# Kernel optimization log

Measured on AMD Instinct MI355X. Metric: run time of the kernel, lower is better.

The kernel has to match this reference:

```python
import math
import jax, jax.numpy as jnp
from jax import lax
import numpy as np

D_MODEL = 1024
BATCH = 2
SEQ = 8192
DEPTH = 4

N_MEM = 256
N_A_LAYERS = DEPTH // 2
N_B_LAYERS = DEPTH - N_A_LAYERS
QBLOCK = 128

TOK_HEADS = 12
HEAD_DIM = 64
MEM_HEADS = 4
MEM_HEAD_DIM = 64
TOK_WIDTH = TOK_HEADS * HEAD_DIM
MEM_WIDTH = MEM_HEADS * MEM_HEAD_DIM
MIX_WIDTH = TOK_WIDTH + MEM_WIDTH

MLA_Q_RANK = 256
MLA_KV_RANK = 128
MLA_NOPE = 64
MLA_ROPE = 32
MLA_V = HEAD_DIM
ROPE_THETA = 10000.0
MLA_IN = MLA_Q_RANK + MLA_KV_RANK + MLA_ROPE + MEM_WIDTH

NSA_GROUPS = 2
NSA_HPG = TOK_HEADS // NSA_GROUPS
NSA_BRANCHES = 3
CMP_LEN = 32
CMP_STRIDE = 16
CMP_HIDDEN = 256
SEL_LEN = 64
SEL_TOPK = 16
WINDOW = 512
NSA_IN = TOK_WIDTH + TOK_HEADS * NSA_BRANCHES + MEM_WIDTH
NSA_KV = NSA_BRANCHES * 2 * NSA_GROUPS * HEAD_DIM

D_FF = 2816

DN_ALPHA = (2 * DEPTH) ** 0.25
DN_BETA = (8 * DEPTH) ** -0.25

LN_EPS = 1e-5
RMS_EPS = 1e-6
NEG = -1e30
FORCE_BONUS = 1e4


def layer_norm(x, g, b):
    xf = x.astype(jnp.float32)
    mu = jnp.mean(xf, -1, keepdims=True)
    var = jnp.mean(jnp.square(xf - mu), -1, keepdims=True)
    return ((xf - mu) * lax.rsqrt(var + LN_EPS) * g + b).astype(x.dtype)


def rms_norm(x, g):
    xf = x.astype(jnp.float32)
    return (xf * lax.rsqrt(jnp.mean(xf * xf, -1, keepdims=True) + RMS_EPS) * g).astype(x.dtype)


def masked_softmax(s, mask, axis=-1):
    s = jnp.where(mask, s.astype(jnp.float32), NEG)
    m = jnp.max(s, axis=axis, keepdims=True)
    e = jnp.exp(s - m) * mask
    return e / jnp.maximum(jnp.sum(e, axis=axis, keepdims=True), 1e-30)


def swiglu(x, w_gu, w_down):
    g, u = jnp.split(x @ w_gu, 2, axis=-1)
    return (jax.nn.silu(g) * u) @ w_down


def rope(x, pos):
    half = x.shape[-1] // 2
    freq = ROPE_THETA ** (-jnp.arange(half, dtype=jnp.float32) / half)
    ang = pos.astype(jnp.float32)[:, None] * freq[None, :]
    cos, sin = jnp.cos(ang), jnp.sin(ang)
    x1, x2 = x[..., :half], x[..., half:]
    return jnp.concatenate([x1 * cos - x2 * sin, x2 * cos + x1 * sin], -1).astype(x.dtype)


def alibi_slopes(n):
    def pow2(k):
        start = 2.0 ** (-8.0 / k)
        return [start ** (i + 1) for i in range(k)]
    if math.log2(n).is_integer():
        s = pow2(n)
    else:
        c = 2 ** math.floor(math.log2(n))
        s = pow2(c) + pow2(2 * c)[0::2][: n - c]
    return np.asarray(s, np.float32)


def memory_attention(q_mem, mem, w_mem_kv):
    B, T, _ = q_mem.shape
    M = mem.shape[1]
    k, v = jnp.split(mem @ w_mem_kv, 2, axis=-1)
    q = q_mem.reshape(B, T, MEM_HEADS, MEM_HEAD_DIM)
    k = k.reshape(B, M, MEM_HEADS, MEM_HEAD_DIM)
    v = v.reshape(B, M, MEM_HEADS, MEM_HEAD_DIM)
    s = jnp.einsum('bthd,bmhd->bhtm', q, k).astype(jnp.float32) * (MEM_HEAD_DIM ** -0.5)
    p = jax.nn.softmax(s, axis=-1).astype(v.dtype)
    return jnp.einsum('bhtm,bmhd->bthd', p, v).reshape(B, T, MEM_WIDTH)


def mla_mix(x, w_in, q_norm_g, kv_norm_g, w_uq, w_ukv, pos):
    B, T, _ = x.shape
    H = TOK_HEADS
    c_q, c_kv, k_r, q_mem = jnp.split(
        x @ w_in, [MLA_Q_RANK, MLA_Q_RANK + MLA_KV_RANK, MLA_Q_RANK + MLA_KV_RANK + MLA_ROPE], axis=-1)
    q = (rms_norm(c_q, q_norm_g) @ w_uq).reshape(B, T, H, MLA_NOPE + MLA_ROPE).transpose(0, 2, 1, 3)
    q = jnp.concatenate([q[..., :MLA_NOPE], rope(q[..., MLA_NOPE:], pos)], -1)
    kv = (rms_norm(c_kv, kv_norm_g) @ w_ukv).reshape(B, T, H, MLA_NOPE + MLA_V).transpose(0, 2, 1, 3)
    k_nope, v = kv[..., :MLA_NOPE], kv[..., MLA_NOPE:]
    k_r = rope(k_r, pos)
    k = jnp.concatenate([k_nope, jnp.broadcast_to(k_r[:, None], (B, H, T, MLA_ROPE))], -1)
    scale = (MLA_NOPE + MLA_ROPE) ** -0.5
    key_pos = jnp.arange(T)

    def block(c):
        t0 = c * QBLOCK
        tq = t0 + jnp.arange(QBLOCK)
        qb = lax.dynamic_slice_in_dim(q, t0, QBLOCK, axis=2)
        s = jnp.einsum('bhqd,bhkd->bhqk', qb, k) * scale
        p = masked_softmax(s, key_pos[None, :] <= tq[:, None]).astype(v.dtype)
        return jnp.einsum('bhqk,bhkd->bqhd', p, v)

    o = lax.map(block, jnp.arange(T // QBLOCK))
    o = o.transpose(1, 0, 2, 3, 4).reshape(B, T, TOK_WIDTH)
    return o, q_mem


def nsa_shared_kv(h, w_kv, cmp_pos, cmp_w1, cmp_b1, cmp_w2):
    B, T, _ = h.shape
    G = NSA_GROUPS
    kv = (h @ w_kv).reshape(B, T, NSA_BRANCHES, 2, G, HEAD_DIM).transpose(2, 3, 0, 4, 1, 5)
    n_cmp = (T - CMP_LEN) // CMP_STRIDE + 1
    idx = np.arange(n_cmp)[:, None] * CMP_STRIDE + np.arange(CMP_LEN)[None, :]

    def compress(z, j):
        blocks = z[:, :, idx] + cmp_pos[j]
        flat = blocks.reshape(B, G, n_cmp, CMP_LEN * HEAD_DIM)
        return jax.nn.gelu(flat @ cmp_w1[j] + cmp_b1[j]) @ cmp_w2[j]

    kc = compress(kv[0, 0], 0)
    vc = compress(kv[0, 1], 1)
    n_sel = T // SEL_LEN
    ks = kv[1, 0].reshape(B, G, n_sel, SEL_LEN, HEAD_DIM)
    vs = kv[1, 1].reshape(B, G, n_sel, SEL_LEN, HEAD_DIM)
    pad = ((0, 0), (0, 0), (WINDOW, 0), (0, 0))
    kw_pad = jnp.pad(kv[2, 0], pad)
    vw_pad = jnp.pad(kv[2, 1], pad)
    return kc, vc, ks, vs, kw_pad, vw_pad


def nsa_mix(x, w_in, kc, vc, ks, vs, kw_pad, vw_pad, slopes):
    B, T, _ = x.shape
    G, HPG = NSA_GROUPS, NSA_HPG
    q, gates, q_mem = jnp.split(x @ w_in, [TOK_WIDTH, TOK_WIDTH + TOK_HEADS * NSA_BRANCHES], axis=-1)
    q = q.reshape(B, T, G, HPG, HEAD_DIM).transpose(0, 2, 3, 1, 4)
    gates = jax.nn.sigmoid(gates.reshape(B, T, G, HPG, NSA_BRANCHES).transpose(0, 2, 3, 1, 4))
    m = slopes.reshape(G, HPG)[None, :, :, None, None]
    n_cmp = kc.shape[2]
    n_sel = ks.shape[2]
    topk = min(SEL_TOPK, n_sel)
    cmp_start = np.arange(n_cmp) * CMP_STRIDE
    cmp_end = jnp.asarray(cmp_start + CMP_LEN - 1)
    cmp_center = jnp.asarray(cmp_start + (CMP_LEN - 1) * 0.5, dtype=jnp.float32)
    sel_start = np.arange(n_sel) * SEL_LEN
    overlap = np.clip(np.minimum(cmp_start[:, None] + CMP_LEN, sel_start[None, :] + SEL_LEN)
                      - np.maximum(cmp_start[:, None], sel_start[None, :]), 0, None)
    agg = jnp.asarray(overlap / CMP_LEN, dtype=jnp.float32)
    blk = jnp.arange(n_sel)
    scale = HEAD_DIM ** -0.5
    gather = jax.vmap(jax.vmap(lambda blocks, i: blocks[i]))

    def block(c):
        t0 = c * QBLOCK
        tq = t0 + jnp.arange(QBLOCK)
        qb = lax.dynamic_slice_in_dim(q, t0, QBLOCK, axis=3)
        gb = lax.dynamic_slice_in_dim(gates, t0, QBLOCK, axis=3)
        dist_c = tq[:, None].astype(jnp.float32) - cmp_center[None, :]
        s_c = jnp.einsum('bghqd,bgnd->bghqn', qb, kc) * scale - m * dist_c
        p_c = masked_softmax(s_c, cmp_end[None, :] <= tq[:, None])
        o_c = jnp.einsum('bghqn,bgnd->bghqd', p_c.astype(vc.dtype), vc)
        imp = jnp.einsum('bghqn,nj->bgqj', p_c, agg)
        cur = tq // SEL_LEN
        forced = (blk[None] == 0) | (blk[None] == cur[:, None]) | (blk[None] == cur[:, None] - 1)
        imp = jnp.where(forced, imp + FORCE_BONUS, imp)
        imp = jnp.where(blk[None] * SEL_LEN <= tq[:, None], imp, NEG)
        _, sel = lax.top_k(imp, topk)
        k_sel = gather(ks, sel)
        v_sel = gather(vs, sel)
        pos_s = sel[..., None] * SEL_LEN + jnp.arange(SEL_LEN)
        dist_s = (tq[None, None, :, None, None] - pos_s)[:, :, None]
        s_s = jnp.einsum('bghqd,bgqkld->bghqkl', qb, k_sel) * scale - m[..., None] * dist_s
        p_s = masked_softmax(s_s, dist_s >= 0, axis=(-2, -1))
        o_s = jnp.einsum('bghqkl,bgqkld->bghqd', p_s.astype(v_sel.dtype), v_sel)
        kw = lax.dynamic_slice_in_dim(kw_pad, t0, WINDOW + QBLOCK, axis=2)
        vw = lax.dynamic_slice_in_dim(vw_pad, t0, WINDOW + QBLOCK, axis=2)
        pos_w = t0 - WINDOW + jnp.arange(WINDOW + QBLOCK)
        dist_w = tq[:, None] - pos_w[None, :]
        mask_w = (dist_w >= 0) & (dist_w < WINDOW) & (pos_w[None, :] >= 0)
        s_w = jnp.einsum('bghqd,bgkd->bghqk', qb, kw) * scale - m * dist_w
        p_w = masked_softmax(s_w, mask_w)
        o_w = jnp.einsum('bghqk,bgkd->bghqd', p_w.astype(vw.dtype), vw)
        o = gb[..., 0:1] * o_c + gb[..., 1:2] * o_s + gb[..., 2:3] * o_w
        return o.transpose(0, 3, 1, 2, 4).reshape(B, QBLOCK, TOK_WIDTH)

    o = lax.map(block, jnp.arange(T // QBLOCK))
    o = o.transpose(1, 0, 2, 3).reshape(B, T, TOK_WIDTH)
    return o, q_mem


def setup_inputs(seed: int = 0) -> dict:
    key = jax.random.key(seed)
    ks = jax.random.split(key, 20)

    def nrm(k, shape, fan_in, gain=1.0):
        return jax.random.normal(k, shape, jnp.float32) * (gain * fan_in ** -0.5)

    def gain(k, shape):
        return 1.0 + 0.02 * jax.random.normal(k, shape, jnp.float32)

    return {
        "x": jax.random.normal(ks[0], (BATCH, SEQ, D_MODEL), jnp.float32),
        "mem": jax.random.normal(ks[1], (BATCH, N_MEM, D_MODEL), jnp.float32),
        "ln_g": gain(ks[2], (DEPTH, 3, D_MODEL)),
        "ln_b": 0.02 * jax.random.normal(ks[3], (DEPTH, 3, D_MODEL), jnp.float32),
        "ffn_w_gu": nrm(ks[4], (DEPTH, 2, D_MODEL, 2 * D_FF), D_MODEL),
        "ffn_w_down": nrm(ks[5], (DEPTH, 2, D_FF, D_MODEL), D_FF, DN_BETA),
        "w_mem_kv": nrm(ks[6], (DEPTH, D_MODEL, 2 * MEM_WIDTH), D_MODEL),
        "w_out": nrm(ks[7], (DEPTH, MIX_WIDTH, D_MODEL), MIX_WIDTH, DN_BETA),
        "mla_w_in": nrm(ks[8], (N_A_LAYERS, D_MODEL, MLA_IN), D_MODEL),
        "mla_q_norm_g": gain(ks[9], (N_A_LAYERS, MLA_Q_RANK)),
        "mla_kv_norm_g": gain(ks[10], (N_A_LAYERS, MLA_KV_RANK)),
        "mla_w_uq": nrm(ks[11], (N_A_LAYERS, MLA_Q_RANK, TOK_HEADS * (MLA_NOPE + MLA_ROPE)), MLA_Q_RANK),
        "mla_w_ukv": nrm(ks[12], (N_A_LAYERS, MLA_KV_RANK, TOK_HEADS * (MLA_NOPE + MLA_V)), MLA_KV_RANK),
        "nsa_w_in": nrm(ks[13], (N_B_LAYERS, D_MODEL, NSA_IN), D_MODEL),
        "nsa_w_kv": nrm(ks[14], (D_MODEL, NSA_KV), D_MODEL),
        "cmp_pos": 0.1 * jax.random.normal(ks[15], (2, CMP_LEN, HEAD_DIM), jnp.float32),
        "cmp_w1": nrm(ks[16], (2, CMP_LEN * HEAD_DIM, CMP_HIDDEN), CMP_LEN * HEAD_DIM),
        "cmp_b1": 0.02 * jax.random.normal(ks[17], (2, CMP_HIDDEN), jnp.float32),
        "cmp_w2": nrm(ks[18], (2, CMP_HIDDEN, HEAD_DIM), CMP_HIDDEN),
    }
# ... rest of the reference not shown
```

## Files before the change

kernel.hip:

```cpp
#include <hip/hip_runtime.h>
#include <hip/hip_cooperative_groups.h>
#include <cstdio>
#include <cstdint>
namespace cg = cooperative_groups;
#ifndef ABL_SEL
#define ABL_SEL 1.f
#endif
#ifndef ABL_CMP
#define ABL_CMP 1.f
#endif
#ifndef ABL_WIN
#define ABL_WIN 1.f
#endif
#ifndef ABL_MEM
#define ABL_MEM 1.f
#endif
#ifndef ABL_MLA
#define ABL_MLA 1.f
#endif
namespace pg8 {
#define PG8_LAS __attribute__((address_space(3)))
typedef unsigned short bf16_t;
typedef short bf16x8 __attribute__((ext_vector_type(8)));
typedef float f32x4 __attribute__((ext_vector_type(4)));
typedef unsigned u32x4 __attribute__((ext_vector_type(4)));
constexpr int BM = 256, BK = 64, HALF = 128, HTB = HALF * BK * 2  , STAGE_BYTES = 8 * HTB, NXCD = 8, WGM = 8;

__host__ __device__ __forceinline__ int lds_byte(int r, int c) { const int st = (r >> 4) * 2 + (c >> 5), rr = r & 15, cc = c & 31, ob = rr * 64 + cc * 2; return st * 1024 + (ob ^ (((ob >> 9) & 1) << 5)); }
__host__ __device__ __forceinline__ void stage_rc(int b, int& R, int& C) { const int st = b / 1024, sb = b % 1024, swz = sb ^ (((sb >> 9) & 1) << 5); R = (st >> 1) * 16 + swz / 64; C = (st & 1) * 32 + (swz % 64) / 2; }
__host__ __device__ __forceinline__ int perm32(int rho) { const int n = rho >> 4, i = rho & 15; return 8 * (i >> 2) + 4 * n + (i & 3); }

struct Unit { int pm, pn; };
struct Gemm { const bf16_t* A; const bf16_t* Bt; int M, N, K, lda; };

struct StaticOrder {
    int nM, nN, nwg, G, c;
    __host__ __device__ void init(int M, int N, int G_, int c_) { nM = M / BM; nN = N / BM; nwg = nM * nN; G = G_; c = c_; }
    __host__ __device__ bool next(int i, Unit& u) const {
        const long L = (long)i * G + c; if (L >= nwg) return false;
        int wgid = (int)L; { const int q = nwg / NXCD, r = nwg % NXCD, xcd = wgid % NXCD, off = wgid / NXCD; wgid = (xcd < r ? xcd * (q + 1) : r * (q + 1) + (xcd - r) * q) + off; }
        const int nig = WGM * nN, gid = wgid / nig, fm = gid * WGM, gsz = (nM - fm) < WGM ? (nM - fm) : WGM;
        u.pm = fm + ((wgid % nig) % gsz); u.pn = (wgid % nig) / gsz; return true;
    }
    __device__ __forceinline__ void a_ready(const Unit&) const {}
    __device__ __forceinline__ void done(const Unit&) const {}
};

typedef _Float16 h16x2 __attribute__((ext_vector_type(2))); typedef _Float16 h16x8 __attribute__((ext_vector_type(8))); typedef float f32x2c __attribute__((ext_vector_type(2)));
__device__ __forceinline__ unsigned cvt_pk_bf16(float lo, float hi) { const f32x2c v = {lo, hi}; const h16x2 h = __builtin_convertvector(v, h16x2); return __builtin_bit_cast(unsigned, h); }
typedef float f32x2 __attribute__((ext_vector_type(2)));
typedef float f32x2 __attribute__((ext_vector_type(2)));
__device__ __forceinline__ float fexp2(float x) { return __builtin_amdgcn_exp2f(x); }
__device__ __forceinline__ float frcp(float x) { return __builtin_amdgcn_rcpf(x); }
__device__ __forceinline__ float sigmoidf_(float x) { return frcp(1.f + fexp2(-1.4426950408889634f * x)); }
__device__ __forceinline__ u32x4 pack8(f32x4 a, f32x4 b) { u32x4 w; w.x = cvt_pk_bf16(a[0], a[1]); w.y = cvt_pk_bf16(a[2], a[3]); w.z = cvt_pk_bf16(b[0], b[1]); w.w = cvt_pk_bf16(b[2], b[3]); return w; }
typedef unsigned u32x2 __attribute__((ext_vector_type(2)));
enum { EP_SWIGLU = 0, EP_RESID = 1, EP_F32 = 2, EP_UQ = 3, EP_UKV = 4, EP_NSAIN = 5, EP_KV = 6, EP_C1 = 7, EP_C2 = 8, EP_MEMKV = 9 };
struct Epi {
    static constexpr bool PERM = true, AFTER_DRAIN = false;
    int mode; bf16_t* o0; bf16_t* o1; float* of; const float* fin; float s0, s1;
    __device__ __forceinline__ void operator()(const f32x4 (&acc)[2][2][4][2], const Unit& u, int wr, int wc, int fr, int fq) const {
        const int rowb = u.pm * BM + wr * 64 + fr;
        const int lc = wc * 32 + 8 * fq;
        if (mode == EP_SWIGLU) {
#pragma unroll
            for (int ai = 0; ai < 2; ++ai)
#pragma unroll
                for (int m = 0; m < 4; ++m) { const size_t row = rowb + ai * HALF + m * 16;
                    f32x4 r[2];
#pragma unroll
                    for (int n = 0; n < 2; ++n) { const f32x4 g = acc[ai][0][m][n], uu = acc[ai][1][m][n];
#pragma unroll
                        for (int i = 0; i < 4; ++i) r[n][i] = g[i] * sigmoidf_(g[i]) * uu[i]; }
                    *(u32x4*)(o0 + row * 2816 + u.pn * 128 + lc) = pack8(r[0], r[1]); }
        } else if (mode == EP_RESID) {
#pragma unroll
            for (int ai = 0; ai < 2; ++ai)
#pragma unroll
                for (int m = 0; m < 4; ++m)
#pragma unroll
                    for (int bj = 0; bj < 2; ++bj) { const size_t off = (size_t)(rowb + ai * HALF + m * 16) * 1024 + u.pn * BM + bj * HALF + lc;
                        const f32x4 b0 = *(const f32x4*)(fin + off), b1 = *(const f32x4*)(fin + off + 4);
                        *(f32x4*)(of + off) = b0 * s0 + acc[ai][bj][m][0] * s1; *(f32x4*)(of + off + 4) = b1 * s0 + acc[ai][bj][m][1] * s1; }
        } else if (mode == EP_F32) {
#pragma unroll
            for (int ai = 0; ai < 2; ++ai)
#pragma unroll
// ... 326 lines not shown
                 WS_HID = 192 * MiB, WS_KCVC = 194 * MiB, WS_SEL = 195 * MiB, WS_GATES = 196 * MiB, WS_Z = 200 * MiB, WS_XB = 264 * MiB, WS_ACT = 296 * MiB,
                 WS_C768 = 296 * MiB, WS_Q = 344 * MiB, WS_K = 384 * MiB, WS_V = 408 * MiB, WS_KR = 432 * MiB, WS_CQN = 433 * MiB, WS_CKVN = 441 * MiB,
                 WS_QMEM = 445 * MiB, WS_MIX = 453 * MiB, WS_OACC = 485 * MiB, WS_END = 533 * MiB;
constexpr int LDS_BYTES = 147456, RING_BYTES = 131072, MISC_OFF = RING_BYTES, IMP_OFF = 49152, IMP_STRIDE = 132;
constexpr float DN_ALPHA = 1.681792830507429f;
__constant__ float ROPE_FREQ[16] = {1.000000000e+00f, 5.623413324e-01f, 3.162277639e-01f, 1.778279394e-01f, 1.000000015e-01f, 5.623413250e-02f, 3.162277490e-02f, 1.778279431e-02f,
                                    9.999999776e-03f, 5.623413250e-03f, 3.162277630e-03f, 1.778279431e-03f, 1.000000047e-03f, 5.623413017e-04f, 3.162277571e-04f, 1.778279402e-04f};
__constant__ float SLOPES[12] = {0.5f, 0.25f, 0.125f, 0.0625f, 0.03125f, 0.015625f, 0.0078125f, 0.00390625f, 0.7071067690849304f, 0.3535533845424652f, 0.1767766922712326f, 0.0883883461356163f};

struct Args { const float* in[19]; float* out; unsigned char* ws; };
struct Ctx {
    LAS unsigned char* lds; unsigned char* ws; const float* const* in; float* out;
    int tid, lane, wave, r32, hi, bid;
};
__device__ __forceinline__ float wave_sum(float v) {
#pragma unroll
    for (int o = 1; o < 64; o <<= 1) v += __shfl_xor(v, o);
    return v;
}
__device__ __forceinline__ unsigned f2bf(float f) { const _Float16 h = (_Float16)f; return (unsigned)__builtin_bit_cast(unsigned short, h); }
__device__ __forceinline__ unsigned pk2(float lo, float hi) { return f2bf(lo) | (f2bf(hi) << 16); }

enum { CM_ID = 0, CM_GU = 1, CM_MLAIN = 2, CM_UQ = 3, CM_NSAIN = 4, CM_C2 = 5 };
__device__ __forceinline__ int colmap(int id, int n) {
    switch (id) {
        case CM_GU: { const int pn = n >> 8, w = n & 255; return w < 128 ? pn * 128 + w : DFF + pn * 128 + (w - 128); }
        case CM_MLAIN: return n < 672 ? n : -1;
        case CM_UQ: { if (n < 768) return (n >> 6) * 96 + (n & 63); const int w = n - 768, tile = w >> 8, half = (w >> 7) & 1, lc = w & 127, h = tile * 8 + (lc >> 4), j = lc & 15; return h < 12 ? h * 96 + 64 + half * 16 + j : -1; }
        case CM_NSAIN: { if (n < 768) return n; if (n < 1024) return 804 + (n - 768); const int gi = n - 1024; return gi < 36 ? 768 + gi : -1; }
        case CM_C2: return n < 64 ? n : -1;
        default: return n;
    }
}
__device__ __forceinline__ void tr_item(const float* W, int K, int N, bf16_t* WT, int id, LAS float* scr, int item, int nblk, int lane) {
    const int kb = item / nblk, nb = item - kb * nblk, k0 = 64 * kb, n0 = 32 * nb;
    const int sc = colmap(id, n0 + (lane & 31));
#pragma unroll 8
    for (int i = 0; i < 32; ++i) { const int kk = 2 * i + (lane >> 5); scr[kk * 33 + (lane & 31)] = sc >= 0 ? W[(size_t)(k0 + kk) * N + sc] : 0.f; }
    asm volatile("s_waitcnt lgkmcnt(0)" ::: "memory");
    const int c = lane & 7;
#pragma unroll
    for (int j = 0; j < 4; ++j) { const int n = (lane >> 3) + 8 * j; const LAS float* s = scr + (8 * c) * 33 + n;
        u32x4 o; o.x = pk2(s[0 * 33], s[1 * 33]); o.y = pk2(s[2 * 33], s[3 * 33]); o.z = pk2(s[4 * 33], s[5 * 33]); o.w = pk2(s[6 * 33], s[7 * 33]);
        *(u32x4*)(WT + (size_t)(n0 + n) * K + k0 + 8 * c) = o; }
    asm volatile("s_waitcnt lgkmcnt(0)" ::: "memory");
}
__device__ __forceinline__ void prologue(const Ctx& C) {
    LAS float* scr = (LAS float*)(C.lds + C.wave * 16384);
    const int gw = C.bid * NWAVES + C.wave, NGW = gridDim.x * NWAVES;
    unsigned char* ws = C.ws;
#define FAM(SRC, SSTR, KK, NS, ND, DST, DSTR, MAPID, CNT) { const int ipm = ((KK) / 64) * ((ND) / 32); if (r < ipm * (CNT)) { const int mi = r / ipm; \
        tr_item((SRC) + (size_t)mi * (SSTR), (KK), (NS), (bf16_t*)(DST) + (size_t)mi * (DSTR), (MAPID), scr, r - mi * ipm, (ND) / 32, C.lane); continue; } r -= ipm * (CNT); }
    constexpr int NITEMS = 8 * 16 * 176 + 8 * 44 * 32 + 4 * 16 * 32 + 2 * 16 * 24 + 2 * 4 * 40 + 2 * 2 * 48 + 2 * 16 * 40 + 16 * 24 + 2 * 32 * 8 + 2 * 4 * 8 + 4 * 16 * 16;
    for (int it = gw; it < NITEMS; it += NGW) {
        int r = it;
        FAM(C.in[4], (size_t)D * 2 * DFF, D, 2 * DFF, 2 * DFF, ws + WS_WGU, (size_t)2 * DFF * D, CM_GU, 8)
        FAM(C.in[5], (size_t)DFF * D, DFF, D, D, ws + WS_WDN, (size_t)D * DFF, CM_ID, 8)
        FAM(C.in[7], (size_t)D * D, D, D, D, ws + WS_WOUT, (size_t)D * D, CM_ID, 4)
        FAM(C.in[8], (size_t)D * 672, D, 672, 768, ws + WS_WMLAIN, (size_t)768 * D, CM_MLAIN, 2)
        FAM(C.in[11], (size_t)256 * 1152, 256, 1152, 1280, ws + WS_WUQ, (size_t)1280 * 256, CM_UQ, 2)
        FAM(C.in[12], (size_t)128 * 1536, 128, 1536, 1536, ws + WS_WUKV, (size_t)1536 * 128, CM_ID, 2)
        FAM(C.in[13], (size_t)D * 1060, D, 1060, 1280, ws + WS_WNSAIN, (size_t)1280 * D, CM_NSAIN, 2)
        FAM(C.in[14], (size_t)0, D, 768, 768, ws + WS_WKV, (size_t)0, CM_ID, 1)
        FAM(C.in[16], (size_t)2048 * 256, 2048, 256, 256, ws + WS_WC1, (size_t)256 * 2048, CM_ID, 2)
        FAM(C.in[18], (size_t)256 * 64, 256, 64, 256, ws + WS_WC2, (size_t)256 * 256, CM_C2, 2)
        FAM(C.in[6], (size_t)D * 512, D, 512, 512, ws + WS_WMEM, (size_t)512 * D, CM_ID, 4)
    }
#undef FAM
    { float* rt = (float*)(ws + WS_ROPE);
      for (int i = C.bid * NTHR + C.tid; i < T * 16; i += gridDim.x * NTHR) {
          const float ang = (float)(i >> 4) * ROPE_FREQ[i & 15];
          const double a = (double)ang, k = __builtin_rint(a * 0.15915494309189535), rr = a - k * 6.283185307179586, r2 = rr * rr;
          double sn = -1.0 / 51090942171709440000.0;
          sn = sn * r2 + 1.0 / 121645100408832000.0; sn = sn * r2 - 1.0 / 355687428096000.0; sn = sn * r2 + 1.0 / 1307674368000.0; sn = sn * r2 - 1.0 / 6227020800.0; sn = sn * r2 + 1.0 / 39916800.0;
          sn = sn * r2 - 1.0 / 362880.0; sn = sn * r2 + 1.0 / 5040.0; sn = sn * r2 - 1.0 / 120.0; sn = sn * r2 + 1.0 / 6.0; sn = sn * r2 * -1.0 + 1.0; sn = sn * rr;
          double cs = 1.0 / 2432902008176640000.0;
          cs = cs * r2 - 1.0 / 6402373705728000.0; cs = cs * r2 + 1.0 / 20922789888000.0; cs = cs * r2 - 1.0 / 87178291200.0; cs = cs * r2 + 1.0 / 479001600.0; cs = cs * r2 - 1.0 / 3628800.0;
          cs = cs * r2 + 1.0 / 40320.0; cs = cs * r2 - 1.0 / 720.0; cs = cs * r2 + 1.0 / 24.0; cs = cs * r2 - 0.5; cs = cs * r2 + 1.0;
          rt[2 * i] = (float)cs; rt[2 * i + 1] = (float)sn; } }
    if (C.bid < 2) {
        const int j = C.bid; const float* w1 = C.in[16] + (size_t)j * 2048 * 256; const float* pos = C.in[15] + (size_t)j * 2048;
        f32x4 acc = {0.f, 0.f, 0.f, 0.f};
        for (int k = C.wave * 256; k < C.wave * 256 + 256; ++k) { const float p = pos[k]; const f32x4 w = *(const f32x4*)(w1 + (size_t)k * 256 + C.lane * 4); acc += w * p; }
        LAS float* red = (LAS float*)(C.lds + 8 * 16384);
        __syncthreads();
        *(LAS f32x4*)(red + C.wave * 256 + C.lane * 4) = acc;
        __syncthreads();
        if (C.tid < 256) { float s = C.in[17][j * 256 + C.tid];
#pragma unroll
            for (int w = 0; w < 8; ++w) s += red[w * 256 + C.tid];
            ((float*)(ws + WS_CMPB))[j * 256 + C.tid] = s; }
    }
    { const f32x4* x4 = (const f32x4*)C.in[0]; u32x2* xb = (u32x2*)(ws + WS_XB);
      for (size_t i = (size_t)C.bid * NTHR + C.tid; i < (size_t)M * D / 4; i += (size_t)gridDim.x * NTHR) { const f32x4 v = x4[i]; u32x2 o; o.x = pk2(v[0], v[1]); o.y = pk2(v[2], v[3]); xb[i] = o; }
      const f32x4* m4 = (const f32x4*)C.in[1]; u32x2* mb = (u32x2*)(ws + WS_MEMB);
      for (size_t i = (size_t)C.bid * NTHR + C.tid; i < (size_t)512 * D / 4; i += (size_t)gridDim.x * NTHR) { const f32x4 v = m4[i]; u32x2 o; o.x = pk2(v[0], v[1]); o.y = pk2(v[2], v[3]); mb[i] = o; } }
}
__device__ __forceinline__ void ln_phase(const Ctx& C, const float* Z, const float* g, const float* b, float* X, bf16_t* XB) {
    const int gw = C.bid * NWAVES + C.wave, NGW = gridDim.x * NWAVES;
    f32x4 gv[4], bv[4];
#pragma unroll
    for (int j = 0; j < 4; ++j) { gv[j] = *(const f32x4*)(g + C.lane * 4 + 256 * j); bv[j] = *(const f32x4*)(b + C.lane * 4 + 256 * j); }
    for (int row = gw; row < M; row += NGW) {
        const f32x4* zr = (const f32x4*)(Z + (size_t)row * D) + C.lane;
        f32x4 v[4]; float s = 0.f;
#pragma unroll
        for (int j = 0; j < 4; ++j) { v[j] = zr[64 * j]; s += (v[j][0] + v[j][1]) + (v[j][2] + v[j][3]); }
        const float mean = wave_sum(s) * (1.f / D); float s2 = 0.f;
#pragma unroll
        for (int j = 0; j < 4; ++j) { v[j] = v[j] - mean; s2 += (v[j][0] * v[j][0] + v[j][1] * v[j][1]) + (v[j][2] * v[j][2] + v[j][3] * v[j][3]); }
        const float rstd = 1.f / sqrtf(wave_sum(s2) * (1.f / D) + 1e-5f);
        f32x4* xo = (f32x4*)(X + (size_t)row * D) + C.lane; u32x2* bo = (u32x2*)(XB + (size_t)row * D) + C.lane;
#pragma unroll
        for (int j = 0; j < 4; ++j) { const f32x4 y = v[j] * rstd * gv[j] + bv[j]; xo[64 * j] = y; u32x2 o; o.x = pk2(y[0], y[1]); o.y = pk2(y[2], y[3]); bo[64 * j] = o; }
    }
}
__device__ __forceinline__ void prep_phase(const Ctx& C, const float* gq, const float* gkv) {
    const int gw = C.bid * NWAVES + C.wave, NGW = gridDim.x * NWAVES;
    unsigned char* ws = C.ws; const float* C768 = (const float*)(ws + WS_C768); const float* rope = (const float*)(ws + WS_ROPE);
    bf16_t* CQN = (bf16_t*)(ws + WS_CQN); bf16_t* CKVN = (bf16_t*)(ws + WS_CKVN); bf16_t* KR = (bf16_t*)(ws + WS_KR); bf16_t* QMEM = (bf16_t*)(ws + WS_QMEM);
    const f32x4 g1 = *(const f32x4*)(gq + C.lane * 4); const f32x4 g2 = *(const f32x4*)(gkv + (C.lane & 31) * 4);
    for (int row = gw; row < M; row += NGW) {
        const float* cr = C768 + (size_t)row * 768;
        const f32x4 cq = *(const f32x4*)(cr + C.lane * 4);
        f32x4 ckv = {0.f, 0.f, 0.f, 0.f}; if (C.lane < 32) ckv = *(const f32x4*)(cr + 256 + C.lane * 4);
        const f32x4 qm = *(const f32x4*)(cr + 416 + C.lane * 4);
        const float rq = 1.f / sqrtf(wave_sum((cq[0] * cq[0] + cq[1] * cq[1]) + (cq[2] * cq[2] + cq[3] * cq[3])) * (1.f / 256.f) + 1e-6f);
        const float rkv = 1.f / sqrtf(wave_sum((ckv[0] * ckv[0] + ckv[1] * ckv[1]) + (ckv[2] * ckv[2] + ckv[3] * ckv[3])) * (1.f / 128.f) + 1e-6f);
        { const f32x4 y = cq * rq * g1; u32x2 o; o.x = pk2(y[0], y[1]); o.y = pk2(y[2], y[3]); *((u32x2*)(CQN + (size_t)row * 256) + C.lane) = o; }
        if (C.lane < 32) { const f32x4 y = ckv * rkv * g2; u32x2 o; o.x = pk2(y[0], y[1]); o.y = pk2(y[2], y[3]); *((u32x2*)(CKVN + (size_t)row * 128) + C.lane) = o; }
        { const f32x4 y = qm * (0.125f * LOG2E); u32x2 o; o.x = pk2(y[0], y[1]); o.y = pk2(y[2], y[3]); *((u32x2*)(QMEM + (size_t)row * 256) + C.lane) = o; }
        if (C.lane < 16) { const float x1 = cr[384 + C.lane], x2 = cr[400 + C.lane]; const int pos = row & (T - 1); const float co = rope[(pos * 16 + C.lane) * 2], si = rope[(pos * 16 + C.lane) * 2 + 1];
            KR[(size_t)row * 32 + C.lane] = (bf16_t)f2bf(x1 * co - x2 * si); KR[(size_t)row * 32 + 16 + C.lane] = (bf16_t)f2bf(x2 * co + x1 * si); }
    }
}
#define STAGE_BUF(b) (C.lds + (b) * ABUF)
#define LDS_ADD(p, v) (void)__hip_atomic_fetch_add((p), (v), __ATOMIC_RELAXED, __HIP_MEMORY_SCOPE_WORKGROUP)
#define LDS_OR(p, v) (void)__hip_atomic_fetch_or((p), (v), __ATOMIC_RELAXED, __HIP_MEMORY_SCOPE_WORKGROUP)
__device__ __forceinline__ void store_o_bf16(const ASt& st, float inv, bf16_t* orow  , int hi) {
#pragma unroll
    for (int g4 = 0; g4 < 4; ++g4) {
        u32x2 w0, w1;
        w0.x = cvt_pk_bf16(st.o0[4 * g4] * inv, st.o0[4 * g4 + 1] * inv); w0.y = cvt_pk_bf16(st.o0[4 * g4 + 2] * inv, st.o0[4 * g4 + 3] * inv);
        w1.x = cvt_pk_bf16(st.o1[4 * g4] * inv, st.o1[4 * g4 + 1] * inv); w1.y = cvt_pk_bf16(st.o1[4 * g4 + 2] * inv, st.o1[4 * g4 + 3] * inv);
        *(u32x2*)(orow + 8 * g4 + 4 * hi) = w0; *(u32x2*)(orow + 32 + 8 * g4 + 4 * hi) = w1;
    }
}
template <bool MEM> __device__ __forceinline__ void mla_unit(const Ctx& C, int layer, int b, int h, int qb) {
    constexpr int DQK = MEM ? 64 : 96;
    unsigned char* ws = C.ws;
    const int t = qb * 256 + C.wave * 32 + C.r32; const size_t row = (size_t)b * T + t;
    bf16x8 qr[DQK / 16];
    const bf16_t *Kp, *Vp, *KRp = nullptr; int pitch;
    if (MEM) {
        const bf16_t* qp = (const bf16_t*)(ws + WS_QMEM) + row * 256 + h * 64 + C.hi * 8;
#pragma unroll
        for (int d0 = 0; d0 < DQK / 16; ++d0) qr[d0] = *(const bf16x8*)(qp + d0 * 16);
        const bf16_t* mk = (const bf16_t*)(ws + WS_MEMKV);
        Kp = mk + ((((size_t)layer * 2 + 0) * 2 + b) * 4 + h) * 256 * 64; Vp = mk + ((((size_t)layer * 2 + 1) * 2 + b) * 4 + h) * 256 * 64; pitch = 64;
    } else {
        const bf16_t* qp = (const bf16_t*)(ws + WS_Q) + row * 1152 + h * 96 + C.hi * 8;
#pragma unroll
        for (int d0 = 0; d0 < DQK / 16; ++d0) qr[d0] = *(const bf16x8*)(qp + d0 * 16);
        Kp = (const bf16_t*)(ws + WS_K) + (size_t)b * T * 768 + h * 64; Vp = (const bf16_t*)(ws + WS_V) + (size_t)b * T * 768 + h * 64; KRp = (const bf16_t*)(ws + WS_KR) + (size_t)b * T * 32; pitch = 768;
    }
    const int nt = MEM ? 4 : 4 * qb + 4, wlast = MEM ? 3 : 4 * qb + (C.wave >> 1), tmin = qb * 256 + C.wave * 32;
    ASt st; ast_init(st);
    TReg R;
    tile_load<!MEM>(R, Kp, pitch, KRp, Vp, pitch, C.tid);
    tile_store<DQK>(R, STAGE_BUF(0), C.tid);
    __syncthreads();
    for (int kt = 0; kt < nt; ++kt) {
        if (kt + 1 < nt) tile_load<!MEM>(R, Kp + (size_t)(kt + 1) * 64 * pitch, pitch, KRp + (size_t)(kt + 1) * 64 * 32, Vp + (size_t)(kt + 1) * 64 * pitch, pitch, C.tid);
// ... 163 lines not shown
        int pb = 0;
        for (int kt = t0; kt <= t1; ++kt) {
            if (kt < t1) tile_load<false>(R, Kp + (size_t)(kt + 1) * 4096, 64, nullptr, Vp + (size_t)(kt + 1) * 4096, 64, C.tid);
            if (kt >= wlo && kt <= whi) {
                const LAS unsigned char* buf = STAGE_BUF(pb);
                f32x16 s0, s1; const int kb = kt * 64 + 4 * C.hi;
                bias_init(s0, s1, sl2, sl2 * (float)(kb - t));
                qk_tile<64>(buf, qr, s0, s1, C.r32, C.hi);
                if (!(kt * 64 + 63 <= tmin && tmax - kt * 64 <= 511)) mask_tile(s0, s1, t - kb, t - kb - 512);
                softmax_pv(st, s0, s1, buf + AVOFF, C.r32, C.hi);
            }
            if (kt < t1) tile_store<64>(R, STAGE_BUF(pb ^ 1), C.tid);
            pb ^= 1;
            __syncthreads();
        }
        const float sc = ast_inv(st) * gates[row * 64 + h * 3 + 2] * ABL_WIN;
#pragma unroll
        for (int r = 0; r < 16; ++r) { a0[r] = st.o0[r] * sc; a1[r] = st.o1[r] * sc; }
    }
    ASt st; ast_init(st);
    {
        const bf16_t* Kp = KVP(1, 0); const bf16_t* Vp = KVP(1, 1);
        LAS unsigned* un = (LAS unsigned*)(C.lds + MISC_OFF + 64);
        if (C.tid < 4) un[C.tid] = 0u;
        __syncthreads();
        { unsigned w0 = selw.x, w1 = selw.y, w2 = selw.z, w3 = selw.w;
#pragma unroll
          for (int o = 1; o < 64; o <<= 1) { w0 |= __shfl_xor(w0, o); w1 |= __shfl_xor(w1, o); w2 |= __shfl_xor(w2, o); w3 |= __shfl_xor(w3, o); }
          if (C.lane == 0) { LDS_OR(un + 0, w0); LDS_OR(un + 1, w1); LDS_OR(un + 2, w2); LDS_OR(un + 3, w3); } }
        __syncthreads();
        const unsigned u0 = un[0], u1 = un[1], u2 = un[2], u3 = un[3];
        int j = next_bit(u0, u1, u2, u3, 0);
        int pb = 0;
        if (j < 128) { tile_load<false>(R, Kp + (size_t)j * 4096, 64, nullptr, Vp + (size_t)j * 4096, 64, C.tid); tile_store<64>(R, STAGE_BUF(0), C.tid); }
        __syncthreads();
        while (j < 128) {
            const int jn = next_bit(u0, u1, u2, u3, j + 1);
            if (jn < 128) tile_load<false>(R, Kp + (size_t)jn * 4096, 64, nullptr, Vp + (size_t)jn * 4096, 64, C.tid);
            const unsigned wsel = j < 32 ? selw.x : (j < 64 ? selw.y : (j < 96 ? selw.z : selw.w));
            const bool mine = (wsel >> (j & 31)) & 1u;
            if (__ballot(mine) != 0ull) {
                const LAS unsigned char* buf = STAGE_BUF(pb);
                f32x16 s0, s1; const int kb = j * 64 + 4 * C.hi;
                bias_init(s0, s1, sl2, sl2 * (float)(kb - t));
                qk_tile<64>(buf, qr, s0, s1, C.r32, C.hi);
                mask_tile(s0, s1, mine ? t - kb : -1000, -1000000);
                softmax_pv(st, s0, s1, buf + AVOFF, C.r32, C.hi);
            }
            if (jn < 128) tile_store<64>(R, STAGE_BUF(pb ^ 1), C.tid);
            pb ^= 1; j = jn;
            __syncthreads();
        }
    }
    {
        const float sc = ast_inv(st) * gates[row * 64 + h * 3 + 1] * ABL_SEL;
        const float* op = (const float*)(ws + WS_OACC) + row * 768 + h * 64 + 4 * C.hi;
        bf16_t* mp = (bf16_t*)(ws + WS_MIX) + row * 1024 + h * 64 + 4 * C.hi;
#pragma unroll
        for (int g4 = 0; g4 < 4; ++g4) {
            const f32x4 c0 = *(const f32x4*)(op + 8 * g4), c1 = *(const f32x4*)(op + 32 + 8 * g4);
            u32x2 w0, w1;
            w0.x = cvt_pk_bf16(c0[0] + a0[4 * g4] + st.o0[4 * g4] * sc, c0[1] + a0[4 * g4 + 1] + st.o0[4 * g4 + 1] * sc);
            w0.y = cvt_pk_bf16(c0[2] + a0[4 * g4 + 2] + st.o0[4 * g4 + 2] * sc, c0[3] + a0[4 * g4 + 3] + st.o0[4 * g4 + 3] * sc);
            w1.x = cvt_pk_bf16(c1[0] + a1[4 * g4] + st.o1[4 * g4] * sc, c1[1] + a1[4 * g4 + 1] + st.o1[4 * g4 + 1] * sc);
            w1.y = cvt_pk_bf16(c1[2] + a1[4 * g4 + 2] + st.o1[4 * g4 + 2] * sc, c1[3] + a1[4 * g4 + 3] + st.o1[4 * g4 + 3] * sc);
            *(u32x2*)(mp + 8 * g4) = w0; *(u32x2*)(mp + 32 + 8 * g4) = w1;
        }
    }
#undef KVP
}
__device__ __forceinline__ void nsa2_phase(const Ctx& C, int layer, unsigned* ctr) {
    LAS int* su = (LAS int*)(C.lds + MISC_OFF);
    const int total = 768 + 256;
    for (;;) {
        __syncthreads();
        if (C.tid == 0) su[0] = (int)atomicAdd(ctr, 1u);
        __syncthreads();
        const int u = su[0];
        if (u >= total) break;
        if (u < 768) { const int qb = 31 - u / 24, bh = u % 24; nsa2_unit(C, bh / 12, bh % 12, qb); }
        else { const int v = u - 768; mla_unit<true>(C, layer, v >> 7, (v >> 5) & 3, v & 31); }
    }
}
struct GJob { const bf16_t* A; const bf16_t* Bt; int M, N, K, lda; pg8::Epi E; };
__device__ __forceinline__ GJob mkjob(const void* A, const void* Bt, int M_, int N_, int K_, int lda, int mode, void* o0, void* o1, float* of, const float* fin, float s0, float s1) {
    GJob j; j.A = (const bf16_t*)A; j.Bt = (const bf16_t*)Bt; j.M = M_; j.N = N_; j.K = K_; j.lda = lda;
    j.E.mode = mode; j.E.o0 = (bf16_t*)o0; j.E.o1 = (bf16_t*)o1; j.E.of = of; j.E.fin = fin; j.E.s0 = s0; j.E.s1 = s1; return j;
}
enum { K_NONE = 0, K_GEMM = 1, K_LN = 2, K_PREP = 3, K_ATT = 4, K_NSA1 = 5, K_NSA2 = 6 };

__global__ void __launch_bounds__(NTHR, 2) yoco_fwd(Args args) {
    extern __shared__ __attribute__((aligned(16))) unsigned char lds_raw[];
    cg::grid_group grid = cg::this_grid();
    float* X = args.out;
#define MAKE_CTX() unsigned char* ws = args.ws; asm volatile("" : "+s"(ws)); Ctx C; C.lds = (LAS unsigned char*)lds_raw; C.ws = ws; C.in = args.in; C.out = args.out; \
    { int t_ = threadIdx.x; asm volatile("" : "+v"(t_)); C.tid = t_; C.lane = t_ & 63; C.wave = __builtin_amdgcn_readfirstlane(t_ >> 6); C.r32 = t_ & 31; C.hi = (t_ >> 5) & 1; int b_ = blockIdx.x; asm volatile("" : "+s"(b_)); C.bid = b_; } \
    unsigned* ctl = (unsigned*)(ws + WS_CTL); float* Z = (float*)(ws + WS_Z); bf16_t* XB = (bf16_t*)(ws + WS_XB); (void)ctl; (void)Z; (void)XB;
    { MAKE_CTX()
    prologue(C); }
    grid.sync();

    for (int L = 0; L < 4; ++L) {
        const bool mla = L < 2;
        const int nsteps = mla ? (L == 1 ? 15 : 12) : 11;
        for (int s = 0; s < nsteps; ++s) {
            MAKE_CTX()
            int kind = K_NONE, nj = 0, lnidx = 0;
            GJob j0, j1; j0 = mkjob(nullptr, nullptr, 0, 0, 0, 0, 0, nullptr, nullptr, nullptr, nullptr, 0.f, 0.f); j1 = j0;
            const int ffn_lo = mla ? 9 : 8;
            const bool inffn1 = s < 3, inffn2 = (s >= ffn_lo && s < ffn_lo + 3);
            if (inffn1 || inffn2) {
                const int f = inffn2 ? 1 : 0, fs = inffn2 ? s - ffn_lo : s;
                const float* xin = (L == 0 && f == 0) ? args.in[0] : X;
                if (fs == 0) { kind = K_GEMM; nj = 1; j0 = mkjob(XB, (bf16_t*)(ws + WS_WGU) + (size_t)(L * 2 + f) * 2 * DFF * D, M, 2 * DFF, D, D, pg8::EP_SWIGLU, ws + WS_ACT, nullptr, nullptr, nullptr, 0.f, 0.f);
                    if (L == 0 && f == 0) { nj = 2; j1 = mkjob(ws + WS_MEMB, ws + WS_WMEM, 512, 2048, D, D, pg8::EP_MEMKV, ws + WS_MEMKV, nullptr, nullptr, nullptr, 0.f, 0.f); } }
                else if (fs == 1) { kind = K_GEMM; nj = 1; j0 = mkjob(ws + WS_ACT, (bf16_t*)(ws + WS_WDN) + (size_t)(L * 2 + f) * D * DFF, M, D, DFF, DFF, pg8::EP_RESID, nullptr, nullptr, Z, xin, DN_ALPHA, 0.5f); }
                else { kind = K_LN; lnidx = f == 0 ? 0 : 2; }
            } else if (mla && s >= 12) {
                if (s == 12) { kind = K_GEMM; nj = 1; j0 = mkjob(XB, ws + WS_WKV, M, 768, D, D, pg8::EP_KV, ws + WS_NSAKV, nullptr, nullptr, nullptr, 0.f, 0.f); }
                else if (s == 13) { kind = K_GEMM; nj = 2;
                    j0 = mkjob(ws + WS_NSAKV, ws + WS_WC1, 2048, 256, 2048, 1024, pg8::EP_C1, ws + WS_HID, nullptr, nullptr, (const float*)(ws + WS_CMPB), 0.f, 0.f);
                    j1 = mkjob((bf16_t*)(ws + WS_NSAKV) + (size_t)4 * T * 64, (bf16_t*)(ws + WS_WC1) + (size_t)256 * 2048, 2048, 256, 2048, 1024, pg8::EP_C1, (bf16_t*)(ws + WS_HID) + (size_t)2048 * 256, nullptr, nullptr, (const float*)(ws + WS_CMPB) + 256, 0.f, 0.f); }
                else { kind = K_GEMM; nj = 2;
                    j0 = mkjob(ws + WS_HID, ws + WS_WC2, 2048, 256, 256, 256, pg8::EP_C2, ws + WS_KCVC, nullptr, nullptr, nullptr, 0.f, 0.f);
                    j1 = mkjob((bf16_t*)(ws + WS_HID) + (size_t)2048 * 256, (bf16_t*)(ws + WS_WC2) + (size_t)256 * 256, 2048, 256, 256, 256, pg8::EP_C2, (bf16_t*)(ws + WS_KCVC) + (size_t)4 * 512 * 64, nullptr, nullptr, nullptr, 0.f, 0.f); }
            } else if (mla) {
                const int ms = s - 3;
                if (ms == 0) { kind = K_GEMM; nj = 1; j0 = mkjob(XB, (bf16_t*)(ws + WS_WMLAIN) + (size_t)L * 768 * D, M, 768, D, D, pg8::EP_F32, nullptr, nullptr, (float*)(ws + WS_C768), nullptr, 0.f, 0.f); }
                else if (ms == 1) kind = K_PREP;
                else if (ms == 2) { kind = K_GEMM; nj = 2;
                    j0 = mkjob(ws + WS_CQN, (bf16_t*)(ws + WS_WUQ) + (size_t)L * 1280 * 256, M, 1280, 256, 256, pg8::EP_UQ, ws + WS_Q, nullptr, nullptr, (const float*)(ws + WS_ROPE), 0.10206207261596577f * LOG2E, 0.f);
                    j1 = mkjob(ws + WS_CKVN, (bf16_t*)(ws + WS_WUKV) + (size_t)L * 1536 * 128, M, 1536, 128, 128, pg8::EP_UKV, ws + WS_K, ws + WS_V, nullptr, nullptr, 0.f, 0.f); }
                else if (ms == 3) kind = K_ATT;
                else if (ms == 4) { kind = K_GEMM; nj = 1; j0 = mkjob(ws + WS_MIX, (bf16_t*)(ws + WS_WOUT) + (size_t)L * D * D, M, D, D, D, pg8::EP_RESID, nullptr, nullptr, Z, X, DN_ALPHA, 1.0f); }
                else { kind = K_LN; lnidx = 1; }
            } else {
                const int ms = s - 3;
                if (ms == 0) { kind = K_GEMM; nj = 1; j0 = mkjob(XB, (bf16_t*)(ws + WS_WNSAIN) + (size_t)(L - 2) * 1280 * D, M, 1280, D, D, pg8::EP_NSAIN, ws + WS_Q, ws + WS_QMEM, (float*)(ws + WS_GATES), nullptr, 0.125f * LOG2E, 0.f); }
                else if (ms == 1) kind = K_NSA1;
                else if (ms == 2) kind = K_NSA2;
                else if (ms == 3) { kind = K_GEMM; nj = 1; j0 = mkjob(ws + WS_MIX, (bf16_t*)(ws + WS_WOUT) + (size_t)L * D * D, M, D, D, D, pg8::EP_RESID, nullptr, nullptr, Z, X, DN_ALPHA, 1.0f); }
                else { kind = K_LN; lnidx = 1; }
            }
            if (kind == K_GEMM) {
                for (int q = 0; q < nj; ++q) {
                    const GJob& J = q ? j1 : j0;
                    pg8::Gemm g{J.A, J.Bt, J.M, J.N, J.K, J.lda}; pg8::StaticOrder S; S.init(J.M, J.N, (int)gridDim.x, C.bid);
                    pg8::gemm_phase<pg8::Epi, pg8::StaticOrder, true, true>((PG8_LAS unsigned char*)C.lds, g, S, J.E);
                }
            } else if (kind == K_LN) {
                ln_phase(C, Z, args.in[2] + (size_t)(L * 3 + lnidx) * D, args.in[3] + (size_t)(L * 3 + lnidx) * D, X, XB);
            } else if (kind == K_PREP) {
                prep_phase(C, args.in[9] + (size_t)L * 256, args.in[10] + (size_t)L * 128);
            } else if (kind == K_ATT) {
                mla_attn_phase(C, L, ctl + 64 * (1 + L), true);
            } else if (kind == K_NSA1) {
                nsa1_phase(C, ctl + 64 * (8 + L));
            } else if (kind == K_NSA2) {
                nsa2_phase(C, L, ctl + 64 * (16 + L));
            }
            grid.sync();
        }
    }
}

extern "C" void kernel_launch(void* const* d_in, const int* in_sizes, int n_in, void* d_out, int out_size, void* d_ws, size_t ws_size, hipStream_t stream) {
    static int grid = 0;
    if (grid == 0) {
        if (n_in != 19 || out_size != M * D || ws_size < WS_END) { fprintf(stderr, "kernel_launch: unexpected shapes (n_in %d, out %d, ws %zu)\n", n_in, out_size, ws_size); grid = -1; return; }
        int dev = 0, cus = 0, per_cu = 0;
        hipGetDevice(&dev); hipDeviceGetAttribute(&cus, hipDeviceAttributeMultiprocessorCount, dev);
        if (hipFuncSetAttribute((const void*)yoco_fwd, hipFuncAttributeMaxDynamicSharedMemorySize, LDS_BYTES) != hipSuccess) { fprintf(stderr, "kernel_launch: hipFuncSetAttribute failed\n"); grid = -1; return; }
        if (hipOccupancyMaxActiveBlocksPerMultiprocessor(&per_cu, (const void*)yoco_fwd, NTHR, LDS_BYTES) != hipSuccess || per_cu < 1) { fprintf(stderr, "kernel_launch: occupancy query gives %d\n", per_cu); per_cu = 1; }
        (void)hipGetLastError();
        grid = cus;
    }
    if (grid < 0) return;
    hipMemsetAsync((char*)d_ws + WS_CTL, 0, CTL_BYTES, stream);
    Args a{};
    for (int i = 0; i < 19; ++i) a.in[i] = (const float*)d_in[i];
    a.out = (float*)d_out; a.ws = (unsigned char*)d_ws;
    void* kargs[] = {&a};
    hipError_t e = hipLaunchCooperativeKernel((const void*)yoco_fwd, dim3(grid), dim3(NTHR), kargs, LDS_BYTES, stream);
    if (e != hipSuccess) fprintf(stderr, "cooperative launch failed: %s (grid %d)\n", hipGetErrorString(e), grid);
}
```

Before: 6.436 ms.

## Replace cooperative grid.sync with hierarchical per-XCD atomic barrier

Adds a two-level barrier in which blocks first arrive on a per-XCD counter, and one leader per XCD then arrives on a top-level counter before releasing its local peers. This barrier replaces grid.sync between all phases by default. The aim is to cut the cost of the many grid-wide syncs by keeping most atomics local to each XCD. It also adds repetition macros (REP_*) for timing experiments, and moves the prologue's reduction scratch in LDS so the barrier state can live in the misc LDS region. The new barrier relies on hardware XCC-id register reads and has spin timeouts, which could silently break synchronisation if a block ever stalls.

```diff
diff --git a/kernel.hip b/kernel.hip
--- a/kernel.hip
+++ b/kernel.hip
@@ -3,6 +3,24 @@
 #include <cstdio>
 #include <cstdint>
 namespace cg = cooperative_groups;
+#ifndef REP_ATT
+#define REP_ATT 1
+#endif
+#ifndef REP_N1
+#define REP_N1 1
+#endif
+#ifndef REP_N2
+#define REP_N2 1
+#endif
+#ifndef REP_SYNC
+#define REP_SYNC 1
+#endif
+#ifndef USE_XBAR
+#define USE_XBAR 1
+#endif
+#ifndef REP_LN
+#define REP_LN 1
+#endif
 #ifndef ABL_SEL
 #define ABL_SEL 1.f
 #endif
@@ -495,13 +513,12 @@
         const int j = C.bid; const float* w1 = C.in[16] + (size_t)j * 2048 * 256; const float* pos = C.in[15] + (size_t)j * 2048;
         f32x4 acc = {0.f, 0.f, 0.f, 0.f};
         for (int k = C.wave * 256; k < C.wave * 256 + 256; ++k) { const float p = pos[k]; const f32x4 w = *(const f32x4*)(w1 + (size_t)k * 256 + C.lane * 4); acc += w * p; }
-        LAS float* red = (LAS float*)(C.lds + 8 * 16384);
-        __syncthreads();
-        *(LAS f32x4*)(red + C.wave * 256 + C.lane * 4) = acc;
+        __syncthreads();
+        *(LAS f32x4*)((LAS float*)(C.lds + C.wave * 16384 + 12288) + C.lane * 4) = acc;
         __syncthreads();
         if (C.tid < 256) { float s = C.in[17][j * 256 + C.tid];
 #pragma unroll
-            for (int w = 0; w < 8; ++w) s += red[w * 256 + C.tid];
+            for (int w = 0; w < 8; ++w) s += ((LAS float*)(C.lds + w * 16384 + 12288))[C.tid];
             ((float*)(ws + WS_CMPB))[j * 256 + C.tid] = s; }
     }
     { const f32x4* x4 = (const f32x4*)C.in[0]; u32x2* xb = (u32x2*)(ws + WS_XB);
@@ -831,6 +848,74 @@
         else { const int v = u - 768; mla_unit<true>(C, layer, v >> 7, (v >> 5) & 3, v & 31); }
     }
 }
+#define XB_TMO      128
+#define XB_XCNT(j)  (256  + 64 * (j))
+#define XB_XSUB(j)  (1280 + 64 * (j))
+#define XB_XGEN(j)  (2304 + 64 * (j))
+#define XB_TOP      3328
+#define XB_TOPGEN   3392
+#define XCD_BAR_WORDS 3456
+#define XB_SPIN_CAP (1u << 18)
+
+__device__ __forceinline__ unsigned xb_ld(unsigned* p)              { return __hip_atomic_load(p, __ATOMIC_RELAXED, __HIP_MEMORY_SCOPE_AGENT); }
+__device__ __forceinline__ unsigned xb_add(unsigned* p, unsigned v) { return __hip_atomic_fetch_add(p, v, __ATOMIC_RELAXED, __HIP_MEMORY_SCOPE_AGENT); }
+__device__ __forceinline__ unsigned xb_xcc_id() { return (unsigned)__builtin_amdgcn_s_getreg((3 << 11) | 20) & 0xFu; }
+#define XB_SPIN(cond, bar) do { unsigned _sp = 0; while (cond) { __builtin_amdgcn_s_sleep(1); \
+    if ((++_sp & 255u) == 0u) { if (xb_ld(&(bar)[XB_TMO])) break; if (_sp > XB_SPIN_CAP) { atomicAdd(&(bar)[XB_TMO], 1u); break; } } } } while (0)
+
+struct XcdBarrier {
+    unsigned* bar; unsigned x;
+    volatile LAS unsigned* st;
+};
+
+__device__ __forceinline__ XcdBarrier xcd_barrier_post(unsigned* bar, volatile LAS unsigned* st) {
+    XcdBarrier b; b.bar = bar; b.x = xb_xcc_id(); b.st = st;
+    if (threadIdx.x == 0) (void)xb_add(&bar[XB_XCNT(b.x)], 1u);
+    return b;
+}
+__device__ __forceinline__ void xcd_barrier_complete(unsigned* bar, unsigned x, unsigned& nloc, unsigned& nx) {
+    const unsigned G = gridDim.x * gridDim.y * gridDim.z;
+    unsigned sum, cnt, mine, sp = 0u;
+    for (;;) {
+        sum = 0u; cnt = 0u; mine = 0u;
+#pragma unroll
+        for (unsigned j = 0; j < 16; ++j) { const unsigned c = xb_ld(&bar[XB_XCNT(j)]); sum += c; cnt += (c > 0u) ? 1u : 0u; mine = (j == x) ? c : mine; }
+        if (sum == G) break;
+        __builtin_amdgcn_s_sleep(1);
+        if ((++sp & 255u) == 0u) { if (xb_ld(&bar[XB_TMO])) break; if (sp > XB_SPIN_CAP) { atomicAdd(&bar[XB_TMO], 1u); break; } }
+    }
+    nloc = mine > 0u ? mine : 1u; nx = cnt > 0u ? cnt : 1u;
+}
+
+__device__ __forceinline__ void xcd_barrier(const XcdBarrier& b) {
+    asm volatile("s_waitcnt vmcnt(0)" ::: "memory");
+    __syncthreads();
+    if (threadIdx.x == 0) {
+        unsigned* bar = b.bar;
+        __builtin_amdgcn_s_waitcnt(0);
+        unsigned nloc = b.st[0], nx = b.st[1];
+        if (nloc == 0u) { xcd_barrier_complete(bar, b.x, nloc, nx); b.st[0] = nloc; b.st[1] = nx; }
+        const unsigned old = xb_add(&bar[XB_XSUB(b.x)], 1u);
+        const unsigned gen = old / nloc;
+        if (old + 1u == (gen + 1u) * nloc) {
+            __builtin_amdgcn_fence(__ATOMIC_RELEASE, "agent");
+            asm volatile("s_waitcnt vmcnt(0)" ::: "memory");
+            const unsigned og = xb_add(&bar[XB_TOP], 1u);
+            const unsigned tg = og / nx;
+            if (og + 1u == (tg + 1u) * nx) xb_add(&bar[XB_TOPGEN], 1u);
+            else XB_SPIN(xb_ld(&bar[XB_TOPGEN]) == tg, bar);
+            __builtin_amdgcn_fence(__ATOMIC_ACQUIRE, "agent");
+            xb_add(&bar[XB_XGEN(b.x)], 1u);
+            asm volatile("s_waitcnt vmcnt(0)" ::: "memory");
+        } else {
+            XB_SPIN(xb_ld(&bar[XB_XGEN(b.x)]) == gen, bar);
+            __builtin_amdgcn_fence(__ATOMIC_ACQUIRE, "agent");
+            asm volatile("s_waitcnt vmcnt(0)" ::: "memory");
+        }
+    }
+    __syncthreads();
+}
+
 struct GJob { const bf16_t* A; const bf16_t* Bt; int M, N, K, lda; pg8::Epi E; };
 __device__ __forceinline__ GJob mkjob(const void* A, const void* Bt, int M_, int N_, int K_, int lda, int mode, void* o0, void* o1, float* of, const float* fin, float s0, float s1) {
     GJob j; j.A = (const bf16_t*)A; j.Bt = (const bf16_t*)Bt; j.M = M_; j.N = N_; j.K = K_; j.lda = lda;
@@ -845,6 +930,15 @@
 #define MAKE_CTX() unsigned char* ws = args.ws; asm volatile("" : "+s"(ws)); Ctx C; C.lds = (LAS unsigned char*)lds_raw; C.ws = ws; C.in = args.in; C.out = args.out; \
     { int t_ = threadIdx.x; asm volatile("" : "+v"(t_)); C.tid = t_; C.lane = t_ & 63; C.wave = __builtin_amdgcn_readfirstlane(t_ >> 6); C.r32 = t_ & 31; C.hi = (t_ >> 5) & 1; int b_ = blockIdx.x; asm volatile("" : "+s"(b_)); C.bid = b_; } \
     unsigned* ctl = (unsigned*)(ws + WS_CTL); float* Z = (float*)(ws + WS_Z); bf16_t* XB = (bf16_t*)(ws + WS_XB); (void)ctl; (void)Z; (void)XB;
+    volatile LAS unsigned* bar_st = (volatile LAS unsigned*)((LAS unsigned char*)lds_raw + MISC_OFF + 128);
+    if (threadIdx.x < 2) bar_st[threadIdx.x] = 0u;
+    __syncthreads();
+    const XcdBarrier xbar = xcd_barrier_post((unsigned*)(args.ws + WS_CTL) + 4096, bar_st);
+#if USE_XBAR
+#define GSYNC() xcd_barrier(xbar)
+#else
+#define GSYNC() grid.sync()
+#endif
     { MAKE_CTX()
     prologue(C); }
     grid.sync();
@@ -898,17 +992,18 @@
                     pg8::gemm_phase<pg8::Epi, pg8::StaticOrder, true, true>((PG8_LAS unsigned char*)C.lds, g, S, J.E);
                 }
             } else if (kind == K_LN) {
-                ln_phase(C, Z, args.in[2] + (size_t)(L * 3 + lnidx) * D, args.in[3] + (size_t)(L * 3 + lnidx) * D, X, XB);
+                for (int rep = 0; rep < REP_LN; ++rep) { ln_phase(C, Z, args.in[2] + (size_t)(L * 3 + lnidx) * D, args.in[3] + (size_t)(L * 3 + lnidx) * D, X, XB); if (rep + 1 < REP_LN) GSYNC(); }
             } else if (kind == K_PREP) {
                 prep_phase(C, args.in[9] + (size_t)L * 256, args.in[10] + (size_t)L * 128);
             } else if (kind == K_ATT) {
-                mla_attn_phase(C, L, ctl + 64 * (1 + L), true);
+                for (int rep = 0; rep < REP_ATT; ++rep) { mla_attn_phase(C, L, ctl + 64 * (1 + L) + 64 * 32 * rep, true); if (rep + 1 < REP_ATT) GSYNC(); }
             } else if (kind == K_NSA1) {
-                nsa1_phase(C, ctl + 64 * (8 + L));
+                for (int rep = 0; rep < REP_N1; ++rep) { nsa1_phase(C, ctl + 64 * (8 + L) + 64 * 32 * rep); if (rep + 1 < REP_N1) GSYNC(); }
             } else if (kind == K_NSA2) {
-                nsa2_phase(C, L, ctl + 64 * (16 + L));
+                for (int rep = 0; rep < REP_N2; ++rep) { nsa2_phase(C, L, ctl + 64 * (16 + L) + 64 * 32 * rep); if (rep + 1 < REP_N2) GSYNC(); }
             }
-            grid.sync();
+            GSYNC();
+            for (int rep = 1; rep < REP_SYNC; ++rep) GSYNC();
         }
     }
 }
```

Result: faster. 5.508 ms (-14.4%).
